# Optimization experiments

Hardware: AMD Instinct MI355X
Metric: run time of the kernel (lower is better)

Reference implementation:

```python
import jax
import jax.numpy as jnp
from jax import lax

D_MODEL = 2048
BATCH = 4
SEQ = 4096
DEPTH = 2

GRID_W = 64
CTX_LEN = 256
HEAD_DIM = 128
EPS = 1e-6
N_MOD = 9
N_BRANCH = 3
FFN_DIM = 256 * ((8 * D_MODEL // 3 + 255) // 256)
A_GROUPS = D_MODEL // (4 * HEAD_DIM)
A_CHUNK = 128
A_WIDTH = A_GROUPS * HEAD_DIM
B_HEADS = D_MODEL // (4 * HEAD_DIM)
B_DK = HEAD_DIM // 2
B_DV = HEAD_DIM
B_KW = B_HEADS * B_DK
B_VW = B_HEADS * B_DV
B_RANK = 16
B_TAU = 16.0
B_CHUNK = 64
C_HEADS = D_MODEL // (2 * HEAD_DIM)
C_KV_HEADS = C_HEADS // 4
C_QW = C_HEADS * HEAD_DIM
C_KVW = C_KV_HEADS * HEAD_DIM
C_WINDOW = 128
C_BLOCK = 128
ROPE_BASE = 10000.0
COL_BK = 0
COL_BV = COL_BK + B_KW
COL_CK = COL_BV + B_VW
COL_CV = COL_CK + C_KVW
CTX_STATE_COLS = COL_CV + C_KVW
COL_AU = CTX_STATE_COLS
COL_AV = COL_AU + A_WIDTH
COL_BQ = COL_AV + A_WIDTH
COL_BG = COL_BQ + B_KW
COL_CQ = COL_BG + B_VW
COL_GATE = COL_CQ + C_QW
IN_COLS = COL_GATE + N_BRANCH * D_MODEL


def rms_norm(x, gain):
    xf = x.astype(jnp.float32)
    y = xf * lax.rsqrt(jnp.mean(xf * xf, axis=-1, keepdims=True) + EPS)
    return (y * gain.astype(jnp.float32)).astype(x.dtype)


def layer_norm(x, gain):
    xf = x.astype(jnp.float32)
    mu = jnp.mean(xf, axis=-1, keepdims=True)
    var = jnp.mean(jnp.square(xf - mu), axis=-1, keepdims=True)
    return ((xf - mu) * lax.rsqrt(var + EPS) * gain.astype(jnp.float32)).astype(x.dtype)


def modulate(h, shift, scale):
    return h * (1 + scale) + shift


def swiglu(h, w_up, w_down):
    gate, val = jnp.split(h @ w_up, 2, axis=-1)
    return (jax.nn.silu(gate) * val) @ w_down


def cols(z, start, width):
    return z[..., start:start + width]


def heads(z, start, width, n, d):
    return cols(z, start, width).reshape(z.shape[0], z.shape[1], n, d)


def flip(t):
    return jnp.flip(t, axis=1)


def rope_axis(x, pos):
    half = x.shape[-1] // 2
    inv_freq = ROPE_BASE ** (-jnp.arange(half, dtype=jnp.float32) / half)
    ang = pos.astype(jnp.float32)[:, None] * inv_freq[None, :]
    cos = jnp.cos(ang)[:, None, :]
    sin = jnp.sin(ang)[:, None, :]
    xf = x.astype(jnp.float32)
    x1, x2 = xf[..., :half], xf[..., half:]
    return jnp.concatenate([x1 * cos - x2 * sin, x1 * sin + x2 * cos], axis=-1).astype(x.dtype)


def rope_2d(x):
    L = x.shape[1]
    rows = L // GRID_W
    row = jnp.repeat(jnp.arange(rows), GRID_W)
    col = jnp.tile(jnp.arange(GRID_W), rows)
    ax = x.shape[-1] // 2
    return jnp.concatenate([rope_axis(x[..., :ax], row), rope_axis(x[..., ax:], col)], axis=-1)


def chunk_spatial_gating(u, v, v_gain, w_s, b_s):
    B_, L, _ = u.shape
    u = jax.nn.gelu(u)
    v = layer_norm(jax.nn.gelu(v), v_gain)
    vr = v.reshape(B_, L // A_CHUNK, A_CHUNK, A_GROUPS, HEAD_DIM)
    mixed = jnp.einsum('gpq,bnqgd->bnpgd', w_s, vr) + b_s.T[None, None, :, :, None]
    return u * mixed.reshape(B_, L, A_WIDTH)


def gla_log_decay(h, w1, w2, bias):
    logit = ((h @ w1) @ w2 + bias).astype(jnp.float32)
    return (jax.nn.log_sigmoid(logit) / B_TAU).reshape(h.shape[0], h.shape[1], B_HEADS, B_DK)


def gla_chunked(q, k, v, g, s0):
    B_, L, H, _ = q.shape
    n = L // B_CHUNK

    def to_chunks(t):
        return t.reshape(B_, n, B_CHUNK, H, t.shape[-1]).transpose(1, 0, 3, 2, 4)

    qc, kc, vc, gc = to_chunks(q), to_chunks(k), to_chunks(v), to_chunks(g)
    bc = jnp.cumsum(gc, axis=3)
    b_last = bc[:, :, :, -1:, :]
    q_in = qc * jnp.exp(bc)
    k_in = kc * jnp.exp(-bc)
    k_out = kc * jnp.exp(b_last - bc)
    mask = jnp.tril(jnp.ones((B_CHUNK, B_CHUNK), dtype=bool))
    attn = jnp.where(mask, jnp.einsum('nbhtd,nbhsd->nbhts', q_in, k_in), 0.0)
    intra = jnp.einsum('nbhts,nbhsv->nbhtv', attn, vc)

    def step(s, inp):
        qi, ko, vi, bl = inp
        o = jnp.einsum('bhtd,bhdv->bhtv', qi, s)
        s = s * jnp.exp(bl[:, :, 0, :])[..., None] + jnp.einsum('bhsd,bhsv->bhdv', ko, vi)
        return s, o

    s_fin, inter = lax.scan(step, s0, (q_in, k_out, vc, b_last))
    o = (intra + inter).transpose(1, 0, 3, 2, 4).reshape(B_, L, H, v.shape[-1])
    return o, s_fin


def gla_final_state(k, v, g):
    b = jnp.cumsum(g, axis=1)
    w = jnp.exp(b[:, -1:] - b)
    return jnp.einsum('blhd,blhv->bhdv', k * w, v)


def gla_output(o, og, gain):
    o = rms_norm(o, gain).reshape(o.shape[0], o.shape[1], B_VW).astype(og.dtype)
    return o * jax.nn.silu(og)


def window_attention(q, k, v, k_ctx, v_ctx, sink):
    B_, L, H, D = q.shape
    KV = k.shape[2]
    G = H // KV
    nb = L // C_BLOCK
    scale = D ** -0.5
    qb = q.reshape(B_, nb, C_BLOCK, KV, G, D)
    pad = ((0, 0), (C_BLOCK, C_BLOCK), (0, 0), (0, 0))

    def band(t):
        tp = jnp.pad(t, pad).reshape(B_, nb + 2, C_BLOCK, KV, D)
        return jnp.concatenate([tp[:, :-2], tp[:, 1:-1], tp[:, 2:]], axis=2)

    kb, vb = band(k), band(v)
    s_loc = jnp.einsum('bnqkgd,bnjkd->bkgnqj', qb, kb).astype(jnp.float32) * scale
    qpos = jnp.arange(nb)[:, None] * C_BLOCK + jnp.arange(C_BLOCK)[None, :]
    kpos = jnp.arange(nb)[:, None] * C_BLOCK - C_BLOCK + jnp.arange(3 * C_BLOCK)[None, :]
    valid = ((jnp.abs(qpos[:, :, None] - kpos[:, None, :]) <= C_WINDOW)
             & (kpos[:, None, :] >= 0) & (kpos[:, None, :] < L))
    s_loc = jnp.where(valid, s_loc, -jnp.inf)
    s_ctx = jnp.einsum('bnqkgd,bjkd->bkgnqj', qb, k_ctx).astype(jnp.float32) * scale
    s_sink = jnp.broadcast_to(sink.astype(jnp.float32).reshape(KV, G)[None, :, :, None, None, None],
                              s_loc.shape[:-1] + (1,))
    p = jax.nn.softmax(jnp.concatenate([s_loc, s_ctx, s_sink], axis=-1), axis=-1)
    n_loc = 3 * C_BLOCK
    n_ctx = k_ctx.shape[1]
    o = (jnp.einsum('bkgnqj,bnjkd->bnqkgd', p[..., :n_loc].astype(v.dtype), vb)
         + jnp.einsum('bkgnqj,bjkd->bnqkgd', p[..., n_loc:n_loc + n_ctx].astype(v.dtype), v_ctx))
    return o.reshape(B_, L, H * D)


def context_attention(q, k, v, sink):
    B_, L, H, D = q.shape
    KV = k.shape[2]
    G = H // KV
    qg = q.reshape(B_, L, KV, G, D)
    s = jnp.einsum('bqkgd,bjkd->bkgqj', qg, k).astype(jnp.float32) * D ** -0.5
    s_sink = jnp.broadcast_to(sink.astype(jnp.float32).reshape(KV, G)[None, :, :, None, None],
                              s.shape[:-1] + (1,))
    p = jax.nn.softmax(jnp.concatenate([s, s_sink], axis=-1), axis=-1)[..., :-1]
    o = jnp.einsum('bkgqj,bjkd->bqkgd', p.astype(v.dtype), v)
    return o.reshape(B_, L, H * D)


def branch_merge(z, a, b, c, w_br_a, w_br_b, w_br_c, w_out):
    g_a, g_b, g_c = jnp.split(jax.nn.sigmoid(cols(z, COL_GATE, N_BRANCH * D_MODEL)), N_BRANCH, axis=-1)
    merged = g_a * (a @ w_br_a) + g_b * (b @ w_br_b) + g_c * (c @ w_br_c)
    return merged @ w_out


def token_mix(h, hc, need_ctx, w_in, a_v_gain, a_ws, a_bs, b_dw1, b_dw2, b_db, b_norm_g,
              c_q_gain, c_k_gain, c_sink, w_br_a, w_br_b, w_br_c, w_out):
    B_ = h.shape[0]
    z = h @ w_in
    zc = hc @ (w_in if need_ctx else w_in[:, :CTX_STATE_COLS])

    a_out = chunk_spatial_gating(cols(z, COL_AU, A_WIDTH), cols(z, COL_AV, A_WIDTH), a_v_gain, a_ws, a_bs)

    def gla_kvg(zz, hh):
        k = heads(zz, COL_BK, B_KW, B_HEADS, B_DK).astype(jnp.float32)
        v = heads(zz, COL_BV, B_VW, B_HEADS, B_DV).astype(jnp.float32)
        g_f = gla_log_decay(hh, b_dw1[0], b_dw2[0], b_db[0])
        g_b = gla_log_decay(hh, b_dw1[1], b_dw2[1], b_db[1])
        return k, v, g_f, g_b

    k, v, g_f, g_b = gla_kvg(z, h)
    q = heads(z, COL_BQ, B_KW, B_HEADS, B_DK).astype(jnp.float32) * B_DK ** -0.5
    kc, vc, gc_f, gc_b = gla_kvg(zc, hc)
    if need_ctx:
        qc = heads(zc, COL_BQ, B_KW, B_HEADS, B_DK).astype(jnp.float32) * B_DK ** -0.5
        zero = jnp.zeros((B_, B_HEADS, B_DK, B_DV), jnp.float32)
        oc_f, s_f = gla_chunked(qc, kc, vc, gc_f, zero)
        oc_b, s_b = gla_chunked(flip(qc), flip(kc), flip(vc), flip(gc_b), zero)
    else:
        s_f = gla_final_state(kc, vc, gc_f)
        s_b = gla_final_state(flip(kc), flip(vc), flip(gc_b))
    o_f, _ = gla_chunked(q, k, v, g_f, s_f)
    o_b, _ = gla_chunked(flip(q), flip(k), flip(v), flip(g_b), s_b)
    b_out = gla_output(o_f + flip(o_b), cols(z, COL_BG, B_VW), b_norm_g)

    def kv_heads(zz):
        kk = rms_norm(heads(zz, COL_CK, C_KVW, C_KV_HEADS, HEAD_DIM), c_k_gain)
        vv = heads(zz, COL_CV, C_KVW, C_KV_HEADS, HEAD_DIM)
        return kk, vv

    k_att, v_att = kv_heads(z)
    kc_att, vc_att = kv_heads(zc)
    q_att = rope_2d(rms_norm(heads(z, COL_CQ, C_QW, C_HEADS, HEAD_DIM), c_q_gain))
    c_out = window_attention(q_att, rope_2d(k_att), v_att, kc_att, vc_att, c_sink)

    out = branch_merge(z, a_out, b_out, c_out, w_br_a, w_br_b, w_br_c, w_out)
    if not need_ctx:
        return out, None
    ac_out = chunk_spatial_gating(cols(zc, COL_AU, A_WIDTH), cols(zc, COL_AV, A_WIDTH), a_v_gain, a_ws, a_bs)
    bc_out = gla_output(oc_f + flip(oc_b), cols(zc, COL_BG, B_VW), b_norm_g)
    qc_att = rms_norm(heads(zc, COL_CQ, C_QW, C_HEADS, HEAD_DIM), c_q_gain)
    cc_out = context_attention(qc_att, kc_att, vc_att, c_sink)
    out_c = branch_merge(zc, ac_out, bc_out, cc_out, w_br_a, w_br_b, w_br_c, w_out)
    return out, out_c


def setup_inputs(seed: int = 0) -> dict:
    key = jax.random.key(seed)
    ks = jax.random.split(key, 24)
    D = D_MODEL

    def nrm(k, shape, scale):
        return jax.random.normal(k, shape, jnp.float32) * scale

    return {
        'x': nrm(ks[0], (BATCH, SEQ, D), 1.0),
        'c': nrm(ks[1], (BATCH, D), 1.0),
# ... rest of the reference not shown
```

## Files before the change

kernel.hip:

```cpp
#include <hip/hip_runtime.h>
#include <cstdio>
#include <cstdint>

#ifndef N_LAUNCH_MODE
#define N_LAUNCH_MODE 1
#endif

#ifndef PROBE_SKIPEPI
#define PROBE_SKIPEPI 0
#endif
namespace pg8 {
#define PG8_LAS __attribute__((address_space(3)))
typedef unsigned short bf16_t;
typedef short bf16x8 __attribute__((ext_vector_type(8)));
typedef float f32x4 __attribute__((ext_vector_type(4)));
typedef unsigned u32x4 __attribute__((ext_vector_type(4)));
typedef unsigned u32x2 __attribute__((ext_vector_type(2)));
constexpr int BM = 256, BK = 64, HALF = 128, HTB = HALF * BK * 2, STAGE_BYTES = 8 * HTB, NXCD = 8, WGM = 8;

__host__ __device__ __forceinline__ int lds_byte(int r, int c) { const int st = (r >> 4) * 2 + (c >> 5), rr = r & 15, cc = c & 31, ob = rr * 64 + cc * 2; return st * 1024 + (ob ^ (((ob >> 9) & 1) << 5)); }
__host__ __device__ __forceinline__ void stage_rc(int b, int& R, int& C) { const int st = b / 1024, sb = b % 1024, swz = sb ^ (((sb >> 9) & 1) << 5); R = (st >> 1) * 16 + swz / 64; C = (st & 1) * 32 + (swz % 64) / 2; }
__host__ __device__ __forceinline__ int perm32(int rho) { const int n = rho >> 4, i = rho & 15; return 8 * (i >> 2) + 4 * n + (i & 3); }

struct Unit { int pm, pn, ks, nt; unsigned koff; };
// ... 332 lines not shown
#pragma unroll
    for (int o = 1; o < 64; o <<= 1) v = fmaxf(v, __shfl_xor(v, o));
    return v;
}
__device__ __forceinline__ float silu_f(float x) { return x / (1.0f + __expf(-x)); }
__device__ __forceinline__ float gelu_tanh(float x) { const float u = 1.5957691216057308f * (x + 0.044715f * x * x * x); return x * __builtin_amdgcn_rcpf(1.0f + __expf(-u)); }
__device__ __forceinline__ float log_sigmoid(float x) { return fminf(x, 0.f) - __logf(1.0f + __expf(-fabsf(x))); }

#define XB_TMO      128
#define XB_XCNT(j)  (256  + 64 * (j))
#define XB_XSUB(j)  (1280 + 64 * (j))
#define XB_XGEN(j)  (2304 + 64 * (j))
#define XB_TOP      3328
#define XB_TOPGEN   3392
#define XCD_BAR_WORDS 3456
#define XB_SPIN_CAP (1u << 18)
__device__ __forceinline__ unsigned xb_ld(unsigned* p)              { return __hip_atomic_load(p, __ATOMIC_RELAXED, __HIP_MEMORY_SCOPE_AGENT); }
__device__ __forceinline__ unsigned xb_add(unsigned* p, unsigned v) { return __hip_atomic_fetch_add(p, v, __ATOMIC_RELAXED, __HIP_MEMORY_SCOPE_AGENT); }
__device__ __forceinline__ unsigned xb_xcc_id() { return (unsigned)__builtin_amdgcn_s_getreg((3 << 11) | 20) & 0xFu; }
#define XB_SPIN(cond, bar) do { unsigned _sp = 0; while (cond) { __builtin_amdgcn_s_sleep(1); \
    if ((++_sp & 255u) == 0u) { if (xb_ld(&(bar)[XB_TMO])) break; if (_sp > XB_SPIN_CAP) { atomicAdd(&(bar)[XB_TMO], 1u); break; } } } } while (0)
struct XcdBarrier { unsigned* bar; unsigned x; volatile LAS unsigned* st; };
__device__ __forceinline__ XcdBarrier xcd_barrier_post(unsigned* bar, volatile LAS unsigned* st) {
    XcdBarrier b; b.bar = bar; b.x = xb_xcc_id(); b.st = st;
    if (threadIdx.x == 0) (void)xb_add(&bar[XB_XCNT(b.x)], 1u);
    return b;
}
__device__ __forceinline__ void xcd_barrier_complete(unsigned* bar, unsigned x, unsigned& nloc, unsigned& nx) {
    const unsigned G = gridDim.x * gridDim.y * gridDim.z;
    unsigned sum, cnt, mine, sp = 0u;
    for (;;) {
        sum = 0u; cnt = 0u; mine = 0u;
#pragma unroll
        for (unsigned j = 0; j < 16; ++j) { const unsigned c = xb_ld(&bar[XB_XCNT(j)]); sum += c; cnt += (c > 0u) ? 1u : 0u; mine = (j == x) ? c : mine; }
        if (sum == G) break;
        __builtin_amdgcn_s_sleep(1);
        if ((++sp & 255u) == 0u) { if (xb_ld(&bar[XB_TMO])) break; if (sp > XB_SPIN_CAP) { atomicAdd(&bar[XB_TMO], 1u); break; } }
    }
    nloc = mine > 0u ? mine : 1u; nx = cnt > 0u ? cnt : 1u;
}
__device__ __forceinline__ void xcd_barrier(const XcdBarrier& b) {
    asm volatile("s_waitcnt vmcnt(0)" ::: "memory");
    __syncthreads();
    if (threadIdx.x == 0) {
        unsigned* bar = b.bar;
        __builtin_amdgcn_s_waitcnt(0);
        unsigned nloc = b.st[0], nx = b.st[1];
        if (nloc == 0u) { xcd_barrier_complete(bar, b.x, nloc, nx); b.st[0] = nloc; b.st[1] = nx; }
        const unsigned old = xb_add(&bar[XB_XSUB(b.x)], 1u);
        const unsigned gen = old / nloc;
        if (old + 1u == (gen + 1u) * nloc) {
            __builtin_amdgcn_fence(__ATOMIC_RELEASE, "agent");
            asm volatile("s_waitcnt vmcnt(0)" ::: "memory");
            const unsigned og = xb_add(&bar[XB_TOP], 1u);
            const unsigned tg = og / nx;
            if (og + 1u == (tg + 1u) * nx) xb_add(&bar[XB_TOPGEN], 1u);
            else XB_SPIN(xb_ld(&bar[XB_TOPGEN]) == tg, bar);
            __builtin_amdgcn_fence(__ATOMIC_ACQUIRE, "agent");
            xb_add(&bar[XB_XGEN(b.x)], 1u);
            asm volatile("s_waitcnt vmcnt(0)" ::: "memory");
        } else {
            XB_SPIN(xb_ld(&bar[XB_XGEN(b.x)]) == gen, bar);
            __builtin_amdgcn_fence(__ATOMIC_ACQUIRE, "agent");
            asm volatile("s_waitcnt vmcnt(0)" ::: "memory");
        }
    }
    __syncthreads();
}

struct Frame {
    LAS unsigned char* lds;
    int tid, lane, wave, G, gw, ngw;
    unsigned char* ws;
};
struct Args { const float* in[24]; float* out; unsigned char* ws; int ph_lo, ph_hi; };
#define WSP(T, off) ((T*)(F.ws + (off)))
__device__ __forceinline__ bf16* wptr(const Frame& F, int l, size_t off) { return (bf16*)(F.ws + WS_W) + (size_t)l * W_LAYER_E + off; }
__device__ __forceinline__ const float* modp(const Frame& F, int l, int bidx, int k) { return (const float*)(F.ws + WS_MOD) + ((size_t)(l * 5 + bidx) * NMOD + k) * D; }

__device__ __forceinline__ int opqv(int v) { asm volatile("" : "+v"(v)); return v; }
__device__ __forceinline__ int opqs(int v) { asm volatile("" : "+s"(v)); return v; }
#define PH_IDS const int tid = opqv(F.tid), lane = tid & 63, wave = opqs(F.wave), gw = blockIdx.x * NWAVES + wave, ngw = F.G * NWAVES; (void)tid; (void)lane; (void)wave; (void)gw; (void)ngw
__device__ __forceinline__ void transpose_item(const float* W, int N, int ldk, bf16* WT, int k0, int nsrc0, int ndst0, LAS float* scr, int lane) {
#pragma unroll 8
    for (int i = 0; i < 32; ++i) { const int kk = 2 * i + (lane >> 5); scr[kk * 33 + (lane & 31)] = W[(size_t)(k0 + kk) * N + nsrc0 + (lane & 31)]; }
    LDS_WAIT(); asm volatile("" ::: "memory");
    const int c = lane & 7;
#pragma unroll
    for (int j = 0; j < 4; ++j) { const int n = (lane >> 3) + 8 * j; const LAS float* s = scr + (8 * c) * 33 + n;
        v4u o; o.x = pk2(s[0 * 33], s[1 * 33]); o.y = pk2(s[2 * 33], s[3 * 33]); o.z = pk2(s[4 * 33], s[5 * 33]); o.w = pk2(s[6 * 33], s[7 * 33]);
        *(v4u*)(WT + (size_t)(ndst0 + n) * ldk + k0 + 8 * c) = o; }
    LDS_WAIT(); asm volatile("" ::: "memory");
}
__device__ __forceinline__ void phase_prologue(const Args& args, Frame& F) {
    PH_IDS;
    LAS float* scr = (LAS float*)(F.lds + wave * 16384);
    constexpr int I_UP = 32 * 352, I_DN = 88 * 64, I_IN = 32 * 320, I_BA = 8 * 64, I_BC = 16 * 64, I_OUT = 32 * 64;
    constexpr int I_LAYER = 2 * I_UP + 2 * I_DN + I_IN + 2 * I_BA + I_BC + I_OUT;
    for (int it = gw; it < 2 * I_LAYER; it += ngw) {
        const int l = it / I_LAYER; int r = it % I_LAYER;
        const float* src; bf16* dst; int N, K; bool up = false; int ldk = 0;
        if (r < 2 * I_UP) { const int f = r / I_UP; r %= I_UP; src = args.in[7] + (size_t)(l * 2 + f) * D * 2 * FFN; dst = wptr(F, l, WO_UP + f * W_UP_E); N = 2 * FFN; K = D; up = true; }
        else if ((r -= 2 * I_UP) < 2 * I_DN) { const int f = r / I_DN; r %= I_DN; src = args.in[8] + (size_t)(l * 2 + f) * FFN * D; dst = wptr(F, l, WO_DN + f * W_DN_E); N = D; K = FFN; }
        else if ((r -= 2 * I_DN) < I_IN) { src = args.in[9] + (size_t)l * D * INC; dst = wptr(F, l, WO_IN); N = INC; K = D; }
        else if ((r -= I_IN) < I_BA) { src = args.in[20] + (size_t)l * 512 * D; dst = wptr(F, l, WO_BRA); N = D; K = 512; ldk = D; }
        else if ((r -= I_BA) < I_BA) { src = args.in[21] + (size_t)l * 512 * D; dst = wptr(F, l, WO_BRA) + 512; N = D; K = 512; ldk = D; }
        else if ((r -= I_BA) < I_BC) { src = args.in[22] + (size_t)l * 1024 * D; dst = wptr(F, l, WO_BRA) + 1024; N = D; K = 1024; ldk = D; }
        else { r -= I_BC; src = args.in[23] + (size_t)l * D * D; dst = wptr(F, l, WO_OUT); N = D; K = D; }
        const int nblk = N / 32, kb = r / nblk, nb = r % nblk, ndst0 = 32 * nb;
        int nsrc0 = ndst0;
        if (up) { const int pn = ndst0 >> 8, w = ndst0 & 255; nsrc0 = (w >> 7) * FFN + 128 * pn + (w & 127); }
        transpose_item(src, N, ldk ? ldk : K, dst, 64 * kb, nsrc0, ndst0, scr, lane);
    }
    for (int l = 0; l < 2; ++l) {
        bf16* dst = wptr(F, l, WO_LR); const float* w1 = args.in[13] + (size_t)l * 2 * D * 16;
        for (int i = blockIdx.x * 512 + tid; i < 32 * D; i += F.G * 512) { const int n = i / D, k = i % D;
            dst[i] = (bf16)f2bf(w1[((size_t)(n >> 4) * D + k) * 16 + (n & 15)]); }
    }
    __syncthreads();
    LAS float* cact = (LAS float*)F.lds;
    LAS float* red = (LAS float*)(F.lds + 40960);
    for (int i = tid; i < 5 * D; i += 512) { const int b = i / D, k = i % D; const float v = b < 4 ? args.in[1][b * D + k] : args.in[3][k]; cact[i] = silu_f(v); }
    __syncthreads();
    for (int u = blockIdx.x; u < 256; u += F.G) {
        const int l = u >> 7, cb = (u & 127) * 144;
        if (tid < 504) {
            const int cg = tid % 36, ks = tid / 36, k0 = ks * 147, k1 = (k0 + 147) < D ? (k0 + 147) : D;
            f32x4 a0 = {0, 0, 0, 0}, a1 = a0, a2 = a0, a3 = a0, a4 = a0;
            const float* wp = args.in[4] + (size_t)l * D * (NMOD * D) + cb + cg * 4;
#pragma unroll 4
            for (int k = k0; k < k1; ++k) { const f32x4 w = *(const f32x4*)(wp + (size_t)k * (NMOD * D));
                a0 += cact[k] * w; a1 += cact[D + k] * w; a2 += cact[2 * D + k] * w; a3 += cact[3 * D + k] * w; a4 += cact[4 * D + k] * w; }
            LAS float* rp = red + ks * 720 + cg * 4;
#pragma unroll
            for (int j = 0; j < 4; ++j) { rp[j] = a0[j]; rp[144 + j] = a1[j]; rp[288 + j] = a2[j]; rp[432 + j] = a3[j]; rp[576 + j] = a4[j]; }
        }
        __syncthreads();
        for (int idx = tid; idx < 720; idx += 512) { const int i = idx / 144, cc = idx % 144; float s = 0.f;
#pragma unroll
            for (int ks = 0; ks < 14; ++ks) s += red[ks * 720 + idx];
            s += args.in[5][(size_t)l * NMOD * D + cb + cc];
            ((float*)(F.ws + WS_MOD))[(size_t)(l * 5 + i) * NMOD * D + cb + cc] = s; }
        __syncthreads();
    }
}

template <int NS> __device__ __forceinline__ void phase_norm(const Args& args, Frame& F, int l, int which, bool first, int nrows, const float* pgate, float pscale) {
    PH_IDS;
    float* xbuf = WSP(float, WS_XBUF); bf16* HA = WSP(bf16, WS_HA);
    const float* gain = args.in[6] + (size_t)(l * 3 + which) * D;
    for (int row = gw; row < nrows; row += ngw) {
        const float* src = first ? (row < ML ? args.in[0] + (size_t)row * D : args.in[2] + (size_t)(row - ML) * D) : xbuf + (size_t)row * D;
        const int bidx = row < ML ? (row >> 12) : 4;
        const float* sh = modp(F, l, bidx, 3 * which), * sc = modp(F, l, bidx, 3 * which + 1);
        f32x4 v[8]; float ss = 0.f;
#pragma unroll
        for (int j = 0; j < 8; ++j) v[j] = ((const f32x4*)src)[lane + 64 * j];
        const bool upd = (pgate != nullptr) && row >= ML;
        if (upd) { const float* pp = WSP(float, WS_PART) + (size_t)(row - ML) * D;
#pragma unroll
            for (int j = 0; j < 8; ++j) { f32x4 pa[NS];
#pragma unroll
                for (int ks = 0; ks < NS; ++ks) pa[ks] = ((const f32x4*)(pp + (size_t)ks * MC * D))[lane + 64 * j];
                f32x4 a = pa[0];
#pragma unroll
                for (int ks = 1; ks < NS; ++ks) a += pa[ks];
                v[j] += pscale * ((const f32x4*)pgate)[lane + 64 * j] * a; } }
#pragma unroll
        for (int j = 0; j < 8; ++j) ss += (v[j].x * v[j].x + v[j].y * v[j].y) + (v[j].z * v[j].z + v[j].w * v[j].w);
        const float rstd = rsqrtf(wave_sum(ss) * (1.f / D) + EPS);
        if ((first && row >= ML) || upd) {
#pragma unroll
            for (int j = 0; j < 8; ++j) ((f32x4*)(xbuf + (size_t)row * D))[lane + 64 * j] = v[j];
        }
#pragma unroll
        for (int j = 0; j < 8; ++j) { const int c4 = lane + 64 * j;
            const f32x4 g = ((const f32x4*)gain)[c4], s1 = ((const f32x4*)sc)[c4], s0 = ((const f32x4*)sh)[c4];
            const f32x4 h = v[j] * rstd * g * (1.f + s1) + s0;
            v2u o; o.x = pk2(h.x, h.y); o.y = pk2(h.z, h.w);
            ((v2u*)(HA + (size_t)row * D))[c4] = o; }
    }
}

__device__ __forceinline__ void lr_block(const Args& args, Frame& F, int l, int rb) {
    PH_IDS;
    const bf16* HA = WSP(bf16, WS_HA); const bf16* W = wptr(F, l, WO_LR); float* LR = WSP(float, WS_LR);
    const int fr = lane & 15, fq = lane >> 4, k0 = 256 * wave;
    f32x4 acc[4][2];
#pragma unroll
    for (int mt = 0; mt < 4; ++mt) { acc[mt][0] = (f32x4){0.f, 0.f, 0.f, 0.f}; acc[mt][1] = acc[mt][0]; }
#pragma unroll 2
    for (int ks = 0; ks < 8; ++ks) { const int k = k0 + 32 * ks + 8 * fq;
        const bf16x8 b0 = *(const bf16x8*)(W + (size_t)fr * D + k), b1 = *(const bf16x8*)(W + (size_t)(16 + fr) * D + k);
#pragma unroll
        for (int mt = 0; mt < 4; ++mt) { const bf16x8 a = *(const bf16x8*)(HA + (size_t)(64 * rb + 16 * mt + fr) * D + k);
            acc[mt][0] = MFMA16(b0, a, acc[mt][0]); acc[mt][1] = MFMA16(b1, a, acc[mt][1]); } }
// ... 338 lines not shown
#pragma unroll
                    for (int kt = 0; kt < 4; ++kt)
#pragma unroll
                        for (int j = 0; j < 4; ++j) { const int dlt = qpos - (64 * jt + 16 * kt + 4 * fq + j); if (dlt > 128 || dlt < -128) s[kt][qt][j] = -__builtin_inff(); } } } }
        bf16x8 pf[2][2];
#pragma unroll
        for (int qt = 0; qt < 2; ++qt) {
            float mx = s[0][qt][0];
#pragma unroll
            for (int kt = 0; kt < 4; ++kt)
#pragma unroll
                for (int j = 0; j < 4; ++j) mx = fmaxf(mx, s[kt][qt][j]);
            mx = fmaxf(mx, __shfl_xor(mx, 16)); mx = fmaxf(mx, __shfl_xor(mx, 32));
            if (__any(mx - mrun[qt] > 8.f)) {
                const float mn = fmaxf(mrun[qt], mx), alpha = __builtin_amdgcn_exp2f(mrun[qt] - mn); mrun[qt] = mn; lsum[qt] *= alpha;
#pragma unroll
                for (int nt = 0; nt < 8; ++nt) o[nt][qt] *= alpha; }
            const float mref = mrun[qt]; float rs = 0.f;
#pragma unroll
            for (int kt = 0; kt < 4; ++kt)
#pragma unroll
                for (int j = 0; j < 4; ++j) { const float p = __builtin_amdgcn_exp2f(s[kt][qt][j] - mref); s[kt][qt][j] = p; rs += p; }
            rs += __shfl_xor(rs, 16); rs += __shfl_xor(rs, 32);
            lsum[qt] += rs;
#pragma unroll
            for (int kp = 0; kp < 2; ++kp) { const v2u lo = pack4(s[2 * kp][qt]), hi = pack4(s[2 * kp + 1][qt]); const v4u w = {lo.x, lo.y, hi.x, hi.y}; pf[qt][kp] = __builtin_bit_cast(bf16x8, w); }
        }
#pragma unroll
        for (int kp = 0; kp < 2; ++kp)
#pragma unroll
            for (int nt = 0; nt < 8; ++nt) { const bf16x8 x = tr_frag(Vb, 272, 2 * kp, 2 * kp + 1, 16 * nt, fr, fq);
                o[nt][0] = MFMA16(x, pf[0][kp], o[nt][0]); o[nt][1] = MFMA16(x, pf[1][kp], o[nt][1]); }
        if (i + 1 < ntl) AT_STORE((i + 1) & 1);
        __syncthreads();
    }
#undef AT_LOAD
#undef AT_STORE
#pragma unroll
    for (int qt = 0; qt < 2; ++qt) { const float inv = 1.f / lsum[qt]; bf16* orow = ABC + (size_t)(qrow0 + qoff + 16 * qt + fr) * D + 1024 + h * 128 + 4 * fq;
#pragma unroll
        for (int nt = 0; nt < 8; ++nt) *(v2u*)(orow + 16 * nt) = pack4(o[nt][qt] * inv); }
}

constexpr int NPL = 13, NPH = 1 + 2 * NPL;
__global__ void __launch_bounds__(NWAVES * 64, 2) fwd_kernel(Args args) {
    extern __shared__ __attribute__((aligned(16))) unsigned char lds[];
    Frame F;
    F.lds = (LAS unsigned char*)lds;
    F.tid = threadIdx.x; F.lane = F.tid & 63; F.wave = __builtin_amdgcn_readfirstlane(F.tid >> 6);
    F.G = gridDim.x; F.gw = blockIdx.x * NWAVES + F.wave; F.ngw = F.G * NWAVES;
    F.ws = args.ws;
    volatile LAS unsigned* MISC = (volatile LAS unsigned*)(F.lds + MISC_OFF);
    for (int u = F.tid; u < (LDS_BYTES - LDSCTL_OFF) / 4; u += NWAVES * 64) ((LAS unsigned*)(F.lds + LDSCTL_OFF))[u] = 0u;
    __syncthreads();
    const int lo = args.ph_lo, hi = args.ph_hi;
    XcdBarrier bar; bar.bar = (unsigned*)(F.ws + WS_CTL) + CW_BAR; bar.x = 0; bar.st = nullptr;
    if (hi - lo > 1) bar = xcd_barrier_post((unsigned*)(F.ws + WS_CTL) + CW_BAR, MISC + 8);
#ifndef PHMASK
#define PHMASK 0xFFFF
#endif
#define EN(j) ((PHMASK >> (j)) & 1)
#ifndef PROBE_DUP
#define PROBE_DUP 0x0
#endif
#define REPS(j) (1 + ((PROBE_DUP >> (j)) & 1))
#define IN(k) (lo <= (k) && (k) < hi)
#define SEAM(k) do { if (IN(k) && IN((k) + 1)) xcd_barrier(bar); } while (0)
    PG8_LAS unsigned char* ring = (PG8_LAS unsigned char*)(F.lds + RING_OFF);
    const int bx = blockIdx.x;

    if (EN(15) && IN(0)) for (int rep = 0; rep < REPS(15); ++rep) { phase_prologue(args, F); } SEAM(0);

    for (int l = 0; l < 2; ++l) {
        const int P = 1 + l * NPL;
        const bool lastl = (l == 1);
        bf16* HA = WSP(bf16, WS_HA); bf16* ACT = WSP(bf16, WS_Z); bf16* Zb = WSP(bf16, WS_Z); bf16* ABC = WSP(bf16, WS_ABC);
        float* xbuf = WSP(float, WS_XBUF);
        const float* PNONE = nullptr;
        bf16* HAc = HA + (size_t)ML * D; bf16* ACTc = ACT + (size_t)ML * FFN; bf16* ABCc = ABC + (size_t)ML * D;
        float* PART = WSP(float, WS_PART);
        if (EN(0) && IN(P + 0)) for (int rep = 0; rep < REPS(0); ++rep) { phase_norm<4>(args, F, l, 0, l == 0, MT, (l == 1 && rep == 0) ? modp(F, 0, 4, 8) : PNONE, 0.5f); } SEAM(P + 0);
        if (EN(1) && IN(P + 1)) for (int rep = 0; rep < REPS(1); ++rep) {
            { pg8::Gemm g{HA, wptr(F, l, WO_UP), D, D}; pg8::TwoPartOrder S; S.init(2 * FFN / 256, D, 2 * FFN / 256, 1, D, F.G, bx);
              pg8::EpiUp E{ACT, FFN, 0}; pg8::gemm_phase<pg8::EpiUp, pg8::TwoPartOrder>(ring, g, S, E); } } SEAM(P + 1);
        if (EN(2) && IN(P + 2)) for (int rep = 0; rep < REPS(2); ++rep) {
            { pg8::Gemm g{ACT, wptr(F, l, WO_DN), FFN, FFN}; pg8::TwoPartOrder S; S.init(D / 256, FFN, D / 256, 4, FFN / 4, F.G, bx);
              pg8::EpiResidPart E{{l == 0 ? args.in[0] : xbuf, xbuf, modp(F, l, 0, 2), NMOD * D, rep + 1 == REPS(2) ? 0.5f : 0.f}, {PART}}; pg8::gemm_phase<pg8::EpiResidPart, pg8::TwoPartOrder>(ring, g, S, E); } } SEAM(P + 2);
        if (EN(3) && IN(P + 3)) for (int rep = 0; rep < REPS(3); ++rep) { phase_norm<4>(args, F, l, 1, false, MT, rep == 0 ? modp(F, l, 4, 2) : PNONE, 0.5f); } SEAM(P + 3);
        if (EN(4) && IN(P + 4)) for (int rep = 0; rep < REPS(4); ++rep) {
            { pg8::Gemm g{HA, wptr(F, l, WO_IN), D, D}; pg8::TwoPartOrder S; S.init(INC / 256, D, (lastl ? 1280 : INC) / 256, 1, D, F.G, bx);
              pg8::EpiBf16 E{Zb, INC, 0, rep + 1 < REPS(4), COL_GATE / 256}; pg8::gemm_phase<pg8::EpiBf16, pg8::TwoPartOrder>(ring, g, S, E); }
            for (int rb = (bx + 192) % F.G; rb < MT / 64; rb += F.G) lr_block(args, F, l, rb);
        } SEAM(P + 4);
        if (EN(5) && IN(P + 5)) for (int rep = 0; rep < REPS(5); ++rep) { phase_prep(args, F, l); __syncthreads(); for (int u = bx; u < 4 * 4 * 68; u += F.G) gla1_unit(args, F, l, u); } SEAM(P + 5);
        if (EN(6) && IN(P + 6)) for (int rep = 0; rep < REPS(6); ++rep) { if (rep == 0) gla_scan(args, F);
            for (int u = bx; u < 512; u += F.G) attn_unit(args, F, l, u);
            __syncthreads();
            for (int u = (bx + 96) % F.G; u < 4 * ((lastl ? ML : MT) / 128); u += F.G) gmlp_unit(args, F, l, u); } SEAM(P + 6);
        if (EN(7) && IN(P + 7)) for (int rep = 0; rep < REPS(7); ++rep) { if (l == 0) { for (int u = 512 + bx; u < 544; u += F.G) attn_unit(args, F, l, u); __syncthreads(); }
            for (int u = (bx + 224) % F.G; u < 4 * 4 * (lastl ? 64 : 68); u += F.G) gla3_unit(args, F, l, lastl ? (u & 3) + 4 * ((u >> 2) % 64 + 68 * (u >> 8)) : u); } SEAM(P + 7);
        const int nMm = (lastl ? ML : MT) / 256;
        if (EN(8) && IN(P + 8)) for (int rep = 0; rep < REPS(8); ++rep) { pg8::Gemm g{ABC, wptr(F, l, WO_BRA), D, D}; pg8::MergeOrder S; S.init(nMm, D / 256, F.G, bx);
            pg8::EpiMergeR E{Zb + COL_GATE, INC, HA}; pg8::gemm_phase<pg8::EpiMergeR, pg8::MergeOrder>(ring, g, S, E); } SEAM(P + 8);
        if (EN(9) && IN(P + 9)) for (int rep = 0; rep < REPS(9); ++rep) {
            { pg8::Gemm g{HA, wptr(F, l, WO_OUT), D, D}; pg8::TwoPartOrder S; S.init(D / 256, D, lastl ? 0 : D / 256, 8, D / 8, F.G, bx);
              pg8::EpiResidPart E{{xbuf, xbuf, modp(F, l, 0, 5), NMOD * D, rep + 1 == REPS(9) ? 1.0f : 0.f}, {PART}}; pg8::gemm_phase<pg8::EpiResidPart, pg8::TwoPartOrder>(ring, g, S, E); } } SEAM(P + 9);
        if (EN(10) && IN(P + 10)) for (int rep = 0; rep < REPS(10); ++rep) { phase_norm<8>(args, F, l, 2, false, lastl ? ML : MT, (!lastl && rep == 0) ? modp(F, l, 4, 5) : PNONE, 1.0f); } SEAM(P + 10);
        if (EN(11) && IN(P + 11)) for (int rep = 0; rep < REPS(11); ++rep) {
            { pg8::Gemm g{HA, wptr(F, l, WO_UP + W_UP_E), D, D}; pg8::TwoPartOrder S; S.init(2 * FFN / 256, D, lastl ? 0 : 2 * FFN / 256, 1, D, F.G, bx);
              pg8::EpiUp E{ACT, FFN, 0}; pg8::gemm_phase<pg8::EpiUp, pg8::TwoPartOrder>(ring, g, S, E); } } SEAM(P + 11);
        if (EN(12) && IN(P + 12)) for (int rep = 0; rep < REPS(12); ++rep) {
            { pg8::Gemm g{ACT, wptr(F, l, WO_DN + W_DN_E), FFN, FFN}; pg8::TwoPartOrder S; S.init(D / 256, FFN, lastl ? 0 : D / 256, 4, FFN / 4, F.G, bx);
              pg8::EpiResidPart E{{xbuf, (lastl && rep + 1 == REPS(12)) ? args.out : xbuf, modp(F, l, 0, 8), NMOD * D, rep + 1 == REPS(12) ? 0.5f : 0.f}, {PART}}; pg8::gemm_phase<pg8::EpiResidPart, pg8::TwoPartOrder>(ring, g, S, E); } }
        if (!lastl) SEAM(P + 12);
    }
#undef IN
#undef SEAM
}

extern "C" void kernel_launch(void* const* d_in, const int* in_sizes, int n_in, void* d_out, int out_size, void* d_ws, size_t ws_size, hipStream_t stream) {
    static int grid = 0;
    if (grid == 0) {
        if (n_in != 24 || out_size != ML * D || ws_size < WS_END) { fprintf(stderr, "kernel_launch: unexpected shapes (n_in %d out %d ws %zu need %zu)\n", n_in, out_size, ws_size, (size_t)WS_END); grid = -1; return; }
        int dev = 0, cus = 0, per_cu = 0;
        if (hipGetDevice(&dev) != hipSuccess || hipDeviceGetAttribute(&cus, hipDeviceAttributeMultiprocessorCount, dev) != hipSuccess) { grid = -1; return; }
        if (hipFuncSetAttribute((const void*)fwd_kernel, hipFuncAttributeMaxDynamicSharedMemorySize, LDS_BYTES) != hipSuccess) { fprintf(stderr, "kernel_launch: hipFuncSetAttribute failed\n"); grid = -1; return; }
        if (hipOccupancyMaxActiveBlocksPerMultiprocessor(&per_cu, (const void*)fwd_kernel, NWAVES * 64, LDS_BYTES) != hipSuccess || per_cu < 1)
            fprintf(stderr, "kernel_launch: occupancy query reports %d blocks per CU\n", per_cu);
        (void)hipGetLastError();
        grid = cus;
    }
    if (grid < 0) return;
    if (hipMemsetAsync((char*)d_ws + WS_CTL, 0, CTL_ZERO_BYTES, stream) != hipSuccess) return;
    Args a{};
    for (int i = 0; i < 24; ++i) a.in[i] = (const float*)d_in[i];
    a.out = (float*)d_out; a.ws = (unsigned char*)d_ws;
#if N_LAUNCH_MODE == 1
    a.ph_lo = 0; a.ph_hi = NPH;
    hipLaunchKernelGGL(fwd_kernel, dim3(grid), dim3(NWAVES * 64), LDS_BYTES, stream, a);
#else
    for (int p = 0; p < NPH; ++p) { a.ph_lo = p; a.ph_hi = p + 1; hipLaunchKernelGGL(fwd_kernel, dim3(grid), dim3(NWAVES * 64), LDS_BYTES, stream, a); }
#endif
}
```

Before: 7.418 ms.

## Defer layer-1 weight conversion into idle block slots of layer-0 phases

```diff
diff --git a/kernel.hip b/kernel.hip
--- a/kernel.hip
+++ b/kernel.hip
@@ -438,8 +438,11 @@
 __device__ __forceinline__ int opqs(int v) { asm volatile("" : "+s"(v)); return v; }
 #define PH_IDS const int tid = opqv(F.tid), lane = tid & 63, wave = opqs(F.wave), gw = blockIdx.x * NWAVES + wave, ngw = F.G * NWAVES; (void)tid; (void)lane; (void)wave; (void)gw; (void)ngw
 __device__ __forceinline__ void transpose_item(const float* W, int N, int ldk, bf16* WT, int k0, int nsrc0, int ndst0, LAS float* scr, int lane) {
-#pragma unroll 8
-    for (int i = 0; i < 32; ++i) { const int kk = 2 * i + (lane >> 5); scr[kk * 33 + (lane & 31)] = W[(size_t)(k0 + kk) * N + nsrc0 + (lane & 31)]; }
+    float tv[32];
+#pragma unroll
+    for (int i = 0; i < 32; ++i) { const int kk = 2 * i + (lane >> 5); tv[i] = W[(size_t)(k0 + kk) * N + nsrc0 + (lane & 31)]; }
+#pragma unroll
+    for (int i = 0; i < 32; ++i) { const int kk = 2 * i + (lane >> 5); scr[kk * 33 + (lane & 31)] = tv[i]; }
     LDS_WAIT(); asm volatile("" ::: "memory");
     const int c = lane & 7;
 #pragma unroll
@@ -448,26 +451,35 @@
         *(v4u*)(WT + (size_t)(ndst0 + n) * ldk + k0 + 8 * c) = o; }
     LDS_WAIT(); asm volatile("" ::: "memory");
 }
+constexpr int I_UP = 32 * 352, I_DN = 88 * 64, I_IN = 32 * 320, I_BA = 8 * 64, I_BC = 16 * 64, I_OUT = 32 * 64;
+constexpr int I_LAYER = 2 * I_UP + 2 * I_DN + I_IN + 2 * I_BA + I_BC + I_OUT;
+__device__ __forceinline__ void conv_item(const Args& args, Frame& F, int l, int r, LAS float* scr, int lane) {
+    const float* src; bf16* dst; int N, K; bool up = false; int ldk = 0;
+    if (r < 2 * I_UP) { const int f = r / I_UP; r %= I_UP; src = args.in[7] + (size_t)(l * 2 + f) * D * 2 * FFN; dst = wptr(F, l, WO_UP + f * W_UP_E); N = 2 * FFN; K = D; up = true; }
+    else if ((r -= 2 * I_UP) < 2 * I_DN) { const int f = r / I_DN; r %= I_DN; src = args.in[8] + (size_t)(l * 2 + f) * FFN * D; dst = wptr(F, l, WO_DN + f * W_DN_E); N = D; K = FFN; }
+    else if ((r -= 2 * I_DN) < I_IN) { src = args.in[9] + (size_t)l * D * INC; dst = wptr(F, l, WO_IN); N = INC; K = D; }
+    else if ((r -= I_IN) < I_BA) { src = args.in[20] + (size_t)l * 512 * D; dst = wptr(F, l, WO_BRA); N = D; K = 512; ldk = D; }
+    else if ((r -= I_BA) < I_BA) { src = args.in[21] + (size_t)l * 512 * D; dst = wptr(F, l, WO_BRA) + 512; N = D; K = 512; ldk = D; }
+    else if ((r -= I_BA) < I_BC) { src = args.in[22] + (size_t)l * 1024 * D; dst = wptr(F, l, WO_BRA) + 1024; N = D; K = 1024; ldk = D; }
+    else { r -= I_BC; src = args.in[23] + (size_t)l * D * D; dst = wptr(F, l, WO_OUT); N = D; K = D; }
+    const int nblk = N / 32, kb = r / nblk, nb = r % nblk, ndst0 = 32 * nb;
+    int nsrc0 = ndst0;
+    if (up) { const int pn = ndst0 >> 8, w = ndst0 & 255; nsrc0 = (w >> 7) * FFN + 128 * pn + (w & 127); }
+    transpose_item(src, N, ldk ? ldk : K, dst, 64 * kb, nsrc0, ndst0, scr, lane);
+}
+__device__ __forceinline__ void conv_slot(const Args& args, Frame& F, int i0, int cnt, int j, int nj) {
+    PH_IDS;
+    if (j < 0 || j >= nj) return;
+    LAS float* scr = (LAS float*)(F.lds + wave * 16384);
+    for (int it = i0 + j * NWAVES + wave; it < i0 + cnt; it += nj * NWAVES) conv_item(args, F, 1, it, scr, lane);
+    __syncthreads();
+}
+constexpr int CS_UP1 = 6400, CS_DN1 = 7680, CS_IN = 7680, CS_MRG = 19712, CS_UP2 = 6400, CS_ALL = CS_UP1 + CS_DN1 + CS_IN + CS_MRG + CS_UP2;
+static_assert(CS_ALL <= I_LAYER, "conversion slots");
 __device__ __forceinline__ void phase_prologue(const Args& args, Frame& F) {
     PH_IDS;
     LAS float* scr = (LAS float*)(F.lds + wave * 16384);
-    constexpr int I_UP = 32 * 352, I_DN = 88 * 64, I_IN = 32 * 320, I_BA = 8 * 64, I_BC = 16 * 64, I_OUT = 32 * 64;
-    constexpr int I_LAYER = 2 * I_UP + 2 * I_DN + I_IN + 2 * I_BA + I_BC + I_OUT;
-    for (int it = gw; it < 2 * I_LAYER; it += ngw) {
-        const int l = it / I_LAYER; int r = it % I_LAYER;
-        const float* src; bf16* dst; int N, K; bool up = false; int ldk = 0;
-        if (r < 2 * I_UP) { const int f = r / I_UP; r %= I_UP; src = args.in[7] + (size_t)(l * 2 + f) * D * 2 * FFN; dst = wptr(F, l, WO_UP + f * W_UP_E); N = 2 * FFN; K = D; up = true; }
-        else if ((r -= 2 * I_UP) < 2 * I_DN) { const int f = r / I_DN; r %= I_DN; src = args.in[8] + (size_t)(l * 2 + f) * FFN * D; dst = wptr(F, l, WO_DN + f * W_DN_E); N = D; K = FFN; }
-        else if ((r -= 2 * I_DN) < I_IN) { src = args.in[9] + (size_t)l * D * INC; dst = wptr(F, l, WO_IN); N = INC; K = D; }
-        else if ((r -= I_IN) < I_BA) { src = args.in[20] + (size_t)l * 512 * D; dst = wptr(F, l, WO_BRA); N = D; K = 512; ldk = D; }
-        else if ((r -= I_BA) < I_BA) { src = args.in[21] + (size_t)l * 512 * D; dst = wptr(F, l, WO_BRA) + 512; N = D; K = 512; ldk = D; }
-        else if ((r -= I_BA) < I_BC) { src = args.in[22] + (size_t)l * 1024 * D; dst = wptr(F, l, WO_BRA) + 1024; N = D; K = 1024; ldk = D; }
-        else { r -= I_BC; src = args.in[23] + (size_t)l * D * D; dst = wptr(F, l, WO_OUT); N = D; K = D; }
-        const int nblk = N / 32, kb = r / nblk, nb = r % nblk, ndst0 = 32 * nb;
-        int nsrc0 = ndst0;
-        if (up) { const int pn = ndst0 >> 8, w = ndst0 & 255; nsrc0 = (w >> 7) * FFN + 128 * pn + (w & 127); }
-        transpose_item(src, N, ldk ? ldk : K, dst, 64 * kb, nsrc0, ndst0, scr, lane);
-    }
+    for (int it = gw; it < I_LAYER + (I_LAYER - CS_ALL); it += ngw) { if (it < I_LAYER) conv_item(args, F, 0, it, scr, lane); else conv_item(args, F, 1, CS_ALL + (it - I_LAYER), scr, lane); }
     for (int l = 0; l < 2; ++l) {
         bf16* dst = wptr(F, l, WO_LR); const float* w1 = args.in[13] + (size_t)l * 2 * D * 16;
         for (int i = blockIdx.x * 512 + tid; i < 32 * D; i += F.G * 512) { const int n = i / D, k = i % D;
@@ -972,15 +984,20 @@
         if (EN(0) && IN(P + 0)) for (int rep = 0; rep < REPS(0); ++rep) { phase_norm<4>(args, F, l, 0, l == 0, MT, (l == 1 && rep == 0) ? modp(F, 0, 4, 8) : PNONE, 0.5f); } SEAM(P + 0);
         if (EN(1) && IN(P + 1)) for (int rep = 0; rep < REPS(1); ++rep) {
             { pg8::Gemm g{HA, wptr(F, l, WO_UP), D, D}; pg8::TwoPartOrder S; S.init(2 * FFN / 256, D, 2 * FFN / 256, 1, D, F.G, bx);
-              pg8::EpiUp E{ACT, FFN, 0}; pg8::gemm_phase<pg8::EpiUp, pg8::TwoPartOrder>(ring, g, S, E); } } SEAM(P + 1);
+              pg8::EpiUp E{ACT, FFN, 0}; pg8::gemm_phase<pg8::EpiUp, pg8::TwoPartOrder>(ring, g, S, E); }
+            if (l == 0 && rep == 0) conv_slot(args, F, 0, CS_UP1, bx - 176, 80);
+            } SEAM(P + 1);
         if (EN(2) && IN(P + 2)) for (int rep = 0; rep < REPS(2); ++rep) {
             { pg8::Gemm g{ACT, wptr(F, l, WO_DN), FFN, FFN}; pg8::TwoPartOrder S; S.init(D / 256, FFN, D / 256, 4, FFN / 4, F.G, bx);
-              pg8::EpiResidPart E{{l == 0 ? args.in[0] : xbuf, xbuf, modp(F, l, 0, 2), NMOD * D, rep + 1 == REPS(2) ? 0.5f : 0.f}, {PART}}; pg8::gemm_phase<pg8::EpiResidPart, pg8::TwoPartOrder>(ring, g, S, E); } } SEAM(P + 2);
+              pg8::EpiResidPart E{{l == 0 ? args.in[0] : xbuf, xbuf, modp(F, l, 0, 2), NMOD * D, rep + 1 == REPS(2) ? 0.5f : 0.f}, {PART}}; pg8::gemm_phase<pg8::EpiResidPart, pg8::TwoPartOrder>(ring, g, S, E); }
+            if (l == 0 && rep == 0) conv_slot(args, F, CS_UP1, CS_DN1, bx - 128, 128);
+            } SEAM(P + 2);
         if (EN(3) && IN(P + 3)) for (int rep = 0; rep < REPS(3); ++rep) { phase_norm<4>(args, F, l, 1, false, MT, rep == 0 ? modp(F, l, 4, 2) : PNONE, 0.5f); } SEAM(P + 3);
         if (EN(4) && IN(P + 4)) for (int rep = 0; rep < REPS(4); ++rep) {
             { pg8::Gemm g{HA, wptr(F, l, WO_IN), D, D}; pg8::TwoPartOrder S; S.init(INC / 256, D, (lastl ? 1280 : INC) / 256, 1, D, F.G, bx);
               pg8::EpiBf16 E{Zb, INC, 0, rep + 1 < REPS(4), COL_GATE / 256}; pg8::gemm_phase<pg8::EpiBf16, pg8::TwoPartOrder>(ring, g, S, E); }
             for (int rb = (bx + 192) % F.G; rb < MT / 64; rb += F.G) lr_block(args, F, l, rb);
+            if (l == 0 && rep == 0) conv_slot(args, F, CS_UP1 + CS_DN1, CS_IN, bx - 160, 96);
         } SEAM(P + 4);
         if (EN(5) && IN(P + 5)) for (int rep = 0; rep < REPS(5); ++rep) { phase_prep(args, F, l); __syncthreads(); for (int u = bx; u < 4 * 4 * 68; u += F.G) gla1_unit(args, F, l, u); } SEAM(P + 5);
         if (EN(6) && IN(P + 6)) for (int rep = 0; rep < REPS(6); ++rep) { if (rep == 0) gla_scan(args, F);
@@ -991,14 +1008,18 @@
             for (int u = (bx + 224) % F.G; u < 4 * 4 * (lastl ? 64 : 68); u += F.G) gla3_unit(args, F, l, lastl ? (u & 3) + 4 * ((u >> 2) % 64 + 68 * (u >> 8)) : u); } SEAM(P + 7);
         const int nMm = (lastl ? ML : MT) / 256;
         if (EN(8) && IN(P + 8)) for (int rep = 0; rep < REPS(8); ++rep) { pg8::Gemm g{ABC, wptr(F, l, WO_BRA), D, D}; pg8::MergeOrder S; S.init(nMm, D / 256, F.G, bx);
-            pg8::EpiMergeR E{Zb + COL_GATE, INC, HA}; pg8::gemm_phase<pg8::EpiMergeR, pg8::MergeOrder>(ring, g, S, E); } SEAM(P + 8);
+            pg8::EpiMergeR E{Zb + COL_GATE, INC, HA}; pg8::gemm_phase<pg8::EpiMergeR, pg8::MergeOrder>(ring, g, S, E);
+            if (l == 0 && rep == 0) conv_slot(args, F, CS_UP1 + CS_DN1 + CS_IN, CS_MRG, bx - 32, 224);
+            } SEAM(P + 8);
         if (EN(9) && IN(P + 9)) for (int rep = 0; rep < REPS(9); ++rep) {
             { pg8::Gemm g{HA, wptr(F, l, WO_OUT), D, D}; pg8::TwoPartOrder S; S.init(D / 256, D, lastl ? 0 : D / 256, 8, D / 8, F.G, bx);
               pg8::EpiResidPart E{{xbuf, xbuf, modp(F, l, 0, 5), NMOD * D, rep + 1 == REPS(9) ? 1.0f : 0.f}, {PART}}; pg8::gemm_phase<pg8::EpiResidPart, pg8::TwoPartOrder>(ring, g, S, E); } } SEAM(P + 9);
         if (EN(10) && IN(P + 10)) for (int rep = 0; rep < REPS(10); ++rep) { phase_norm<8>(args, F, l, 2, false, lastl ? ML : MT, (!lastl && rep == 0) ? modp(F, l, 4, 5) : PNONE, 1.0f); } SEAM(P + 10);
         if (EN(11) && IN(P + 11)) for (int rep = 0; rep < REPS(11); ++rep) {
             { pg8::Gemm g{HA, wptr(F, l, WO_UP + W_UP_E), D, D}; pg8::TwoPartOrder S; S.init(2 * FFN / 256, D, lastl ? 0 : 2 * FFN / 256, 1, D, F.G, bx);
-              pg8::EpiUp E{ACT, FFN, 0}; pg8::gemm_phase<pg8::EpiUp, pg8::TwoPartOrder>(ring, g, S, E); } } SEAM(P + 11);
+              pg8::EpiUp E{ACT, FFN, 0}; pg8::gemm_phase<pg8::EpiUp, pg8::TwoPartOrder>(ring, g, S, E); }
+            if (l == 0 && rep == 0) conv_slot(args, F, CS_UP1 + CS_DN1 + CS_IN + CS_MRG, CS_UP2, bx - 176, 80);
+            } SEAM(P + 11);
         if (EN(12) && IN(P + 12)) for (int rep = 0; rep < REPS(12); ++rep) {
             { pg8::Gemm g{ACT, wptr(F, l, WO_DN + W_DN_E), FFN, FFN}; pg8::TwoPartOrder S; S.init(D / 256, FFN, lastl ? 0 : D / 256, 4, FFN / 4, F.G, bx);
               pg8::EpiResidPart E{{xbuf, (lastl && rep + 1 == REPS(12)) ? args.out : xbuf, modp(F, l, 0, 8), NMOD * D, rep + 1 == REPS(12) ? 0.5f : 0.f}, {PART}}; pg8::gemm_phase<pg8::EpiResidPart, pg8::TwoPartOrder>(ring, g, S, E); } }
```

Measured after the change: 7.394 ms. About the same (-0.3%).
